# Optimization experiments

Measured on AMD Instinct MI355X. Metric: run time of the kernel, lower is better.

The kernel has to match this reference:

```python
import math
import jax
import jax.numpy as jnp
from jax import lax


D_MODEL = 1024
BATCH = 8
SEQ = 4096
DEPTH = 2

GRID_W = 64
CTX_LEN = 256
N_BRANCH = 3
MIX_W = 512
SHORT_CONV = 4
DN_H = 4
DN_DK = 128
DN_DV = MIX_W // DN_H
DN_W = DN_H * DN_DK
DN_CHUNK = 64
LRU_W = MIX_W
LRU_G = 8
LRU_BS = LRU_W // LRU_G
LRU_C = 8.0
DA_H = 4
DA_D = 64
DA_DV = MIX_W // DA_H
DA_QW = DA_H * 2 * DA_D
ATTN_BLOCK = 128
ROPE_BASE = 10000.0
ROPE_NF = DA_D // 4
D_FF = -(-8 * D_MODEL // (3 * 256)) * 256
SPLIT = (DN_W, DN_W, DN_H * DN_DV, DN_H * DN_DV, 2 * DN_H, 2 * DN_H, LRU_W, LRU_W, DA_QW, DA_QW, DA_H * DA_DV, N_BRANCH * D_MODEL)
IN_COLS = sum(SPLIT)


def rmsnorm(x, w, eps=1e-6):
    xf = x.astype(jnp.float32)
    y = xf * lax.rsqrt(jnp.mean(xf * xf, axis=-1, keepdims=True) + eps) * w.astype(jnp.float32)
    return y.astype(x.dtype)


def l2norm(x, eps=1e-6):
    xf = x.astype(jnp.float32)
    return xf * lax.rsqrt(jnp.sum(xf * xf, axis=-1, keepdims=True) + eps)


def modulate(h, shift, scale):
    return h * (1.0 + scale[:, None]) + shift[:, None]


def split_cols(p):
    out, start = [], 0
    for size in SPLIT:
        out.append(p[..., start:start + size])
        start += size
    return out


def flip_t(t):
    return jnp.flip(t, axis=1)


def ident_t(t):
    return t


def centred_dwconv(x, w):
    K = w.shape[0]
    left = (K - 1) // 2
    T = x.shape[1]
    xp = jnp.pad(x, ((0, 0), (left, K - 1 - left), (0, 0)))
    y = xp[:, 0:T] * w[0]
    for j in range(1, K):
        y = y + xp[:, j:j + T] * w[j]
    return y


def axial_angles(n_tokens):
    rows = n_tokens // GRID_W
    row = jnp.repeat(jnp.arange(rows, dtype=jnp.float32), GRID_W)
    col = jnp.tile(jnp.arange(GRID_W, dtype=jnp.float32), rows)
    inv = ROPE_BASE ** (-jnp.arange(ROPE_NF, dtype=jnp.float32) / ROPE_NF)
    return jnp.stack([row[:, None] * inv, col[:, None] * inv], axis=1)


def rope_2d(x, rope_cs):
    cos, sin = rope_cs
    B, T, H, Dh = x.shape
    xr = x.astype(jnp.float32).reshape(B, T, H, 2, 2, Dh // 4)
    x1, x2 = xr[..., 0, :], xr[..., 1, :]
    cos = cos[None, :, None]
    sin = sin[None, :, None]
    out = jnp.stack([x1 * cos - x2 * sin, x2 * cos + x1 * sin], axis=-2)
    return out.reshape(B, T, H, Dh).astype(x.dtype)


def gated_delta_chunked(q, k, v, g, beta, s0):
    B, T, H, DK = q.shape
    DV = v.shape[-1]
    C = DN_CHUNK
    N = T // C

    def to_chunks(t):
        t = t.astype(jnp.float32).reshape((B, N, C, H) + t.shape[3:])
        return jnp.moveaxis(t, (1, 3), (0, 2))

    q = to_chunks(q) * (DK ** -0.5)
    k = to_chunks(k)
    v = to_chunks(v)
    beta = to_chunks(beta)
    g = jnp.cumsum(to_chunks(g), axis=-1)
    incl = jnp.tril(jnp.ones((C, C), dtype=bool))
    strict = jnp.tril(jnp.ones((C, C), dtype=bool), -1)
    diff = g[..., :, None] - g[..., None, :]
    decay = jnp.where(incl, jnp.exp(jnp.where(incl, diff, 0.0)), 0.0)
    kb = k * beta[..., None]
    lower = jnp.where(strict, jnp.einsum('nbhid,nbhjd->nbhij', kb, k) * decay, 0.0)
    a_mat = lower + jnp.eye(C, dtype=jnp.float32)
    w = lax.linalg.triangular_solve(a_mat, kb * jnp.exp(g)[..., None], left_side=True, lower=True, unit_diagonal=True)
    u = lax.linalg.triangular_solve(a_mat, v * beta[..., None], left_side=True, lower=True, unit_diagonal=True)
    qk = jnp.where(incl, jnp.einsum('nbhid,nbhjd->nbhij', q, k) * decay, 0.0)
    q_in = q * jnp.exp(g)[..., None]
    k_out = k * jnp.exp(g[..., -1:] - g)[..., None]
    g_end = jnp.exp(g[..., -1])

    def step(s, inp):
        q_n, w_n, u_n, qk_n, ko_n, ge_n = inp
        v_new = u_n - jnp.einsum('bhck,bhkv->bhcv', w_n, s)
        o = jnp.einsum('bhck,bhkv->bhcv', q_n, s) + jnp.einsum('bhij,bhjv->bhiv', qk_n, v_new)
        s = s * ge_n[..., None, None] + jnp.einsum('bhck,bhcv->bhkv', ko_n, v_new)
        return s, o

    s_fin, o = lax.scan(step, s0.astype(jnp.float32), (q_in, w, u, qk, k_out, g_end))
    o = jnp.moveaxis(o, (0, 2), (1, 3)).reshape(B, T, H, DV)
    return o, s_fin


def deltanet_branch(pc, pl, conv_w, a_log, dt_bias, out_norm, need_ctx):
    def prep(q, k, v, a, b):
        B, T, _ = q.shape
        qkv = jax.nn.silu(centred_dwconv(jnp.concatenate([q, k, v], axis=-1), conv_w))
        q, k, v = jnp.split(qkv, [DN_W, 2 * DN_W], axis=-1)
        q = l2norm(q.reshape(B, T, DN_H, DN_DK))
        k = l2norm(k.reshape(B, T, DN_H, DN_DK))
        v = v.reshape(B, T, DN_H, DN_DV)
        g = -jnp.exp(a_log.astype(jnp.float32)) * jax.nn.softplus(a.reshape(B, T, 2, DN_H).astype(jnp.float32) + dt_bias.astype(jnp.float32))
        bt = jax.nn.sigmoid(b.reshape(B, T, 2, DN_H).astype(jnp.float32))
        return q, k, v, g, bt

    qc, kc, vc, gc, bc = prep(pc[0], pc[1], pc[2], pc[4], pc[5])
    ql, kl, vl, gl, bl = prep(pl[0], pl[1], pl[2], pl[4], pl[5])
    B = ql.shape[0]
    outs_c, outs_l = [], []
    for d in range(2):
        f = flip_t if d else ident_t
        s0 = jnp.zeros((B, DN_H, DN_DK, DN_DV), jnp.float32)
        oc, s_ctx = gated_delta_chunked(f(qc), f(kc), f(vc), f(gc[:, :, d]), f(bc[:, :, d]), s0)
        ol, _ = gated_delta_chunked(f(ql), f(kl), f(vl), f(gl[:, :, d]), f(bl[:, :, d]), s_ctx)
        outs_c.append(f(oc))
        outs_l.append(f(ol))

    def finish(o, z):
        B, T = z.shape[:2]
        o = rmsnorm(o, out_norm) * jax.nn.silu(z.reshape(B, T, DN_H, DN_DV).astype(jnp.float32))
        return o.reshape(B, T, DN_H * DN_DV).astype(z.dtype)

    y_l = finish(outs_l[0] + outs_l[1], pl[3])
    y_c = finish(outs_c[0] + outs_c[1], pc[3]) if need_ctx else None
    return y_c, y_l


def rglru_coeffs(xb, wa, ba, wi, bi, lam):
    B, T, W = xb.shape
    xg = xb.reshape(B, T, LRU_G, LRU_BS)
    r = jax.nn.sigmoid((jnp.einsum('btgi,gij->btgj', xg, wa).reshape(B, T, W) + ba).astype(jnp.float32))
    i = jax.nn.sigmoid((jnp.einsum('btgi,gij->btgj', xg, wi).reshape(B, T, W) + bi).astype(jnp.float32))
    log_a = -LRU_C * r * jax.nn.softplus(-lam.astype(jnp.float32))
    a = jnp.exp(log_a)
    b = jnp.sqrt(1.0 - jnp.exp(2.0 * log_a)) * (i * xb.astype(jnp.float32))
    return a, b


def linear_scan(a, b, h0):
    def combine(e1, e2):
        a1, b1 = e1
        a2, b2 = e2
        return a1 * a2, a2 * b1 + b2
    a_cum, b_cum = lax.associative_scan(combine, (a, b), axis=1)
    return b_cum + a_cum * h0[:, None, :]


def rglru_branch(pc, pl, conv_w, conv_b, wa, ba, wi, bi, lam, need_ctx):
    xc = centred_dwconv(pc[0], conv_w) + conv_b
    xl = centred_dwconv(pl[0], conv_w) + conv_b
    B = xl.shape[0]
    hs_c, hs_l = [], []
    for d in range(2):
        f = flip_t if d else ident_t
        a, b = rglru_coeffs(f(xc), wa[d], ba[d], wi[d], bi[d], lam[d])
        h_c = linear_scan(a, b, jnp.zeros((B, LRU_W), jnp.float32))
        a, b = rglru_coeffs(f(xl), wa[d], ba[d], wi[d], bi[d], lam[d])
        h_l = linear_scan(a, b, h_c[:, -1])
        hs_c.append(f(h_c))
        hs_l.append(f(h_l))

    def finish(h, y):
        return (h * jax.nn.gelu(y.astype(jnp.float32))).astype(y.dtype)

    y_l = finish(hs_l[0] + hs_l[1], pl[1])
    y_c = finish(hs_c[0] + hs_c[1], pc[1]) if need_ctx else None
    return y_c, y_l


def diff_attend(q1, q2, k1, k2, v, lam):
    scale = DA_D ** -0.5
    s1 = jnp.einsum('bqhd,bkhd->bhqk', q1.astype(jnp.float32), k1) * scale
    s2 = jnp.einsum('bqhd,bkhd->bhqk', q2.astype(jnp.float32), k2) * scale
    p = jax.nn.softmax(s1, axis=-1) - lam * jax.nn.softmax(s2, axis=-1)
    return jnp.einsum('bhqk,bkhv->bqhv', p, v)


def diffattn_branch(pc, pl, rope_cs, lam_vecs, sub_norm, lam_init, need_ctx):
    def heads(q, k, v):
        B, T, _ = q.shape
        q = q.reshape(B, T, DA_H, 2, DA_D)
        k = k.reshape(B, T, DA_H, 2, DA_D)
        return q[..., 0, :], q[..., 1, :], k[..., 0, :], k[..., 1, :], v.reshape(B, T, DA_H, DA_DV)

    q1c, q2c, k1c, k2c, vc = heads(pc[0], pc[1], pc[2])
    q1l, q2l, k1l, k2l, vl = heads(pl[0], pl[1], pl[2])
    q1l = rope_2d(q1l, rope_cs)
    q2l = rope_2d(q2l, rope_cs)
    k1l = rope_2d(k1l, rope_cs)
    k2l = rope_2d(k2l, rope_cs)
    lv = lam_vecs.astype(jnp.float32)
    lam = jnp.exp(jnp.sum(lv[0] * lv[1])) - jnp.exp(jnp.sum(lv[2] * lv[3])) + lam_init
    k1c32, k2c32, vc32 = k1c.astype(jnp.float32), k2c.astype(jnp.float32), vc.astype(jnp.float32)
    k1 = jnp.concatenate([k1c32, k1l.astype(jnp.float32)], axis=1)
    k2 = jnp.concatenate([k2c32, k2l.astype(jnp.float32)], axis=1)
    v = jnp.concatenate([vc32, vl.astype(jnp.float32)], axis=1)
    B, T = q1l.shape[:2]
    nb = T // ATTN_BLOCK

    def blocks(t):
        return jnp.moveaxis(t.reshape(B, nb, ATTN_BLOCK, DA_H, DA_D), 1, 0)

    o_l = lax.map(lambda qq: diff_attend(qq[0], qq[1], k1, k2, v, lam), (blocks(q1l), blocks(q2l)))
    o_l = jnp.moveaxis(o_l, 0, 1).reshape(B, T, DA_H, DA_DV)

    def finish(o, like):
        o = rmsnorm(o, sub_norm, 1e-5) * (1.0 - lam_init)
        return o.reshape(o.shape[0], o.shape[1], DA_H * DA_DV).astype(like.dtype)

    y_l = finish(o_l, pl[2])
    if need_ctx:
        y_c = finish(diff_attend(q1c, q2c, k1c32, k2c32, vc32, lam), pc[2])
    else:
        y_c = None
    return y_c, y_l


def merge_branches(ya, yb, yc, gate_logits, w_branch, w_out):
    B, T, _ = ya.shape
# ... rest of the reference not shown
```

## Files before the change

kernel.hip:

```cpp
#include <hip/hip_runtime.h>
#include <hip/hip_cooperative_groups.h>
#include <cstdio>
#include <cstdint>
namespace cg = cooperative_groups;

#ifndef MEGA
#define MEGA 1
#endif

typedef unsigned short bf16_t;
typedef short bf16x8 __attribute__((ext_vector_type(8)));
typedef float f32x4 __attribute__((ext_vector_type(4)));
typedef unsigned u32x4 __attribute__((ext_vector_type(4)));
typedef unsigned u32x2 __attribute__((ext_vector_type(2)));
#define DEV __device__ __forceinline__

constexpr int D = 1024, NB = 8, SEQ = 4096, CTXL = 256, SB = 4352, MR = NB * SB, PW = 4096, DFF = 2816;
constexpr int C_DNQ = 0, C_DNK = 512, C_DNV = 1024, C_DNZ = 1536, C_LX = 2048, C_LG = 2560, C_DAQ = 3072, C_DAK = 3584;
constexpr int NIN = 4736;
constexpr int GLD = 80;

enum { I_X = 0, I_C, I_CTX, I_CCTX, I_WMOD, I_BMOD, I_NMIX, I_NFFN, I_WIN, I_DNCONV, I_DNALOG, I_DNDT, I_DNNORM, I_LCW, I_LCB,
       I_LWA, I_LBA, I_LWI, I_LBI, I_LLAM, I_DALAM, I_DANORM, I_WBR, I_WOUT, I_WFG, I_WFU, I_WFD, I_NFIN };

constexpr size_t al256(size_t x) { return (x + 255) & ~(size_t)255; }
constexpr size_t O_CTL = 0;
constexpr size_t O_MOD = 4096;
constexpr size_t O_ROPE = al256(O_MOD + (size_t)2 * 9 * 6144 * 4);
constexpr size_t O_WT = al256(O_ROPE + 64 * 16 * 2 * 4);
constexpr size_t W_IN = 0, W_GATE = W_IN + (size_t)NIN * 1024, W_BR = W_GATE + (size_t)3072 * 1024, W_OUT = W_BR + (size_t)3 * 1024 * 512,
                 W_GU = W_OUT + (size_t)1024 * 1024, W_DN = W_GU + (size_t)5632 * 1024, W_END = W_DN + (size_t)1024 * 2816;
constexpr size_t O_HCTX = al256(O_WT + W_END * 2);
constexpr size_t O_U = al256(O_HCTX + (size_t)2048 * 1024 * 4);
constexpr size_t O_P = al256(O_U + (size_t)MR * 1024 * 2);
constexpr size_t O_AB = al256(O_P + (size_t)MR * PW * 2);
constexpr size_t O_TA = al256(O_AB + (size_t)MR * 16 * 4);
constexpr size_t O_TA2 = al256(O_TA + (size_t)MR * 512 * 2);
constexpr size_t O_VT = al256(O_TA2 + (size_t)MR * 512 * 2);
constexpr size_t WS_END = al256(O_VT + (size_t)MR * 512 * 2);

constexpr int LDS_BYTES = 140 * 1024;

struct Params {
    const float* in[28];
    float* out;
    unsigned char* ws;
};

DEV int get_tid() { int t = threadIdx.x; asm volatile("" : "+v"(t)); return t; }
DEV float bf2f(bf16_t h) { return __uint_as_float(((unsigned)h) << 16); }
DEV bf16_t f2bf(float f) { unsigned u = __float_as_uint(f); u += 0x7fffu + ((u >> 16) & 1u); return (bf16_t)(u >> 16); }
typedef float f32x2_ __attribute__((ext_vector_type(2)));
typedef __bf16 bf16x2_ __attribute__((ext_vector_type(2)));
DEV unsigned pack2(float a, float b) { const f32x2_ v = {a, b}; return __builtin_bit_cast(unsigned, __builtin_convertvector(v, bf16x2_)); }
DEV float sigm(float x) { return __builtin_amdgcn_rcpf(1.f + __expf(-x)); }
DEV float silu(float x) { return x * __builtin_amdgcn_rcpf(1.f + __expf(-x)); }
DEV float softplus(float x) { return x > 20.f ? x : log1pf(expf(x)); }
DEV float softplus_fast(float x) { const float e = __expf(x); return x > 15.f ? x : (e < 0.01f ? e * (1.f - e * (0.5f - e * 0.33333333f)) : __logf(1.f + e)); }
DEV float gelu_tanh(float x) { float u = 0.7978845608028654f * (x + 0.044715f * x * x * x); float t = 1.f - 2.f * __builtin_amdgcn_rcpf(1.f + __expf(2.f * u)); return 0.5f * x * (1.f + t); }
DEV f32x4 mfma16(bf16x8 a, bf16x8 b, f32x4 c) { return __builtin_amdgcn_mfma_f32_16x16x32_bf16(a, b, c, 0, 0, 0); }
DEV void mfma16a(f32x4& c, bf16x8 a, bf16x8 b) { asm volatile("v_mfma_f32_16x16x32_bf16 %0, %1, %2, %0" : "+a"(c) : "v"(a), "v"(b)); }
DEV float lo16(unsigned v) { return __uint_as_float(v << 16); }
DEV float hi16(unsigned v) { return __uint_as_float(v & 0xffff0000u); }

DEV bf16_t* wsb(const Params& p, size_t off) { return (bf16_t*)(p.ws + off); }
DEV float* wsf(const Params& p, size_t off) { return (float*)(p.ws + off); }
DEV float* hrow(const Params& p, int r) { int b = r / SB, s = r - b * SB; return s < CTXL ? wsf(p, O_HCTX) + (size_t)(b * CTXL + s) * D : p.out + (size_t)(b * SEQ + s - CTXL) * D; }
DEV const float* xrow(const Params& p, int r) { int b = r / SB, s = r - b * SB; return s < CTXL ? p.in[I_CTX] + (size_t)(b * CTXL + s) * D : p.in[I_X] + (size_t)(b * SEQ + s - CTXL) * D; }
DEV int modrow(int r) { int b = r / SB, s = r - b * SB; return s < CTXL ? 8 : b; }

template <int MT, int NT>
DEV void gemm_core(const bf16_t* __restrict__ A, int lda, const bf16_t* __restrict__ Bt, int ldb, int K, f32x4 (&acc)[MT][NT], bf16_t* smem_) {
    constexpr int SA = 32 * MT * GLD, SBB = 32 * NT * GLD;
    bf16_t* sA = smem_; bf16_t* sB = smem_ + 2 * SA;
    const int tid = get_tid(), lane = tid & 63, wv = tid >> 6, wr = wv >> 1, wc = wv & 1, l15 = lane & 15, quad = lane >> 4;
    const int lr = tid >> 3, lc = (tid & 7) * 8;
    u32x4 ra0[MT], rb0[NT], ra1[MT], rb1[NT];
    const bf16_t* Ap = A + (size_t)lr * lda + lc;
    const bf16_t* Bp = Bt + (size_t)lr * ldb + lc;
    const int nk = K >> 6;
#define GLOAD(RA, RB, KT) { const int ko_ = (KT) * 64; _Pragma("unroll") for (int i = 0; i < MT; ++i) RA[i] = *(const u32x4*)(Ap + (size_t)(32 * i) * lda + ko_); \
                            _Pragma("unroll") for (int i = 0; i < NT; ++i) RB[i] = *(const u32x4*)(Bp + (size_t)(32 * i) * ldb + ko_); }
#define LSTORE(RA, RB, BUF) { _Pragma("unroll") for (int i = 0; i < MT; ++i) *(u32x4*)(sA + (BUF) * SA + (lr + 32 * i) * GLD + lc) = RA[i]; \
                              _Pragma("unroll") for (int i = 0; i < NT; ++i) *(u32x4*)(sB + (BUF) * SBB + (lr + 32 * i) * GLD + lc) = RB[i]; }
#define COMPUTE(BUF) { _Pragma("unroll") for (int ks = 0; ks < 2; ++ks) { bf16x8 af[MT], bfr[NT]; \
        _Pragma("unroll") for (int mt = 0; mt < MT; ++mt) af[mt] = *(const bf16x8*)(sA + (BUF) * SA + (wr * MT * 16 + mt * 16 + l15) * GLD + ks * 32 + quad * 8); \
        _Pragma("unroll") for (int nt = 0; nt < NT; ++nt) bfr[nt] = *(const bf16x8*)(sB + (BUF) * SBB + (wc * NT * 16 + nt * 16 + l15) * GLD + ks * 32 + quad * 8); \
        _Pragma("unroll") for (int mt = 0; mt < MT; ++mt) _Pragma("unroll") for (int nt = 0; nt < NT; ++nt) mfma16a(acc[mt][nt], bfr[nt], af[mt]); } }
    GLOAD(ra0, rb0, 0);
    GLOAD(ra1, rb1, 1);
    __syncthreads();
    LSTORE(ra0, rb0, 0);
    GLOAD(ra0, rb0, 2);
    __syncthreads();
    int kt = 0;
#pragma unroll 1
    for (; kt + 4 < nk; kt += 2) {
        COMPUTE(0);
        LSTORE(ra1, rb1, 1);
        GLOAD(ra1, rb1, kt + 3);
        __syncthreads();
        COMPUTE(1);
        LSTORE(ra0, rb0, 0);
        GLOAD(ra0, rb0, kt + 4);
        __syncthreads();
    }
    COMPUTE(0);
    LSTORE(ra1, rb1, 1);
    GLOAD(ra1, rb1, kt + 3);
    __syncthreads();
    COMPUTE(1);
    LSTORE(ra0, rb0, 0);
    __syncthreads();
    COMPUTE(0);
    LSTORE(ra1, rb1, 1);
    __syncthreads();
    COMPUTE(1);
    __syncthreads();
#undef GLOAD
#undef LSTORE
#undef COMPUTE
    static_assert(NT == 4, "the accumulator fence is written for NT == 4");
#pragma unroll
    for (int mt = 0; mt < MT; ++mt) {
        if (mt == 0) asm volatile("s_nop 15\n\ts_nop 15" : "+a"(acc[mt][0]), "+a"(acc[mt][1]), "+a"(acc[mt][2]), "+a"(acc[mt][3]));
        else asm volatile("s_nop 0" : "+a"(acc[mt][0]), "+a"(acc[mt][1]), "+a"(acc[mt][2]), "+a"(acc[mt][3]));
    }
}
template <int MT, int NT>
DEV void gemm_core1(const bf16_t* __restrict__ A, int lda, const bf16_t* __restrict__ Bt, int ldb, int K, f32x4 (&acc)[MT][NT], bf16_t* sA, bf16_t* sB) {
    const int tid = get_tid(), lane = tid & 63, wv = tid >> 6, wr = wv >> 1, wc = wv & 1, l15 = lane & 15, quad = lane >> 4;
    const int lr = tid >> 3, lc = (tid & 7) * 8;
    u32x4 ra[MT], rb[NT];
    const bf16_t* Ap = A + (size_t)lr * lda + lc;
    const bf16_t* Bp = Bt + (size_t)lr * ldb + lc;
#pragma unroll
    for (int i = 0; i < MT; ++i) ra[i] = *(const u32x4*)(Ap + (size_t)(32 * i) * lda);
#pragma unroll
    for (int i = 0; i < NT; ++i) rb[i] = *(const u32x4*)(Bp + (size_t)(32 * i) * ldb);
    const int nk = K >> 6;
    for (int kt = 0; kt < nk; ++kt) {
        __syncthreads();
#pragma unroll
        for (int i = 0; i < MT; ++i) *(u32x4*)(sA + (lr + 32 * i) * GLD + lc) = ra[i];
#pragma unroll
        for (int i = 0; i < NT; ++i) *(u32x4*)(sB + (lr + 32 * i) * GLD + lc) = rb[i];
        __syncthreads();
        if (kt + 1 < nk) {
            const int ko = (kt + 1) * 64;
#pragma unroll
            for (int i = 0; i < MT; ++i) ra[i] = *(const u32x4*)(Ap + (size_t)(32 * i) * lda + ko);
#pragma unroll
            for (int i = 0; i < NT; ++i) rb[i] = *(const u32x4*)(Bp + (size_t)(32 * i) * ldb + ko);
        }
#pragma unroll
        for (int ks = 0; ks < 2; ++ks) {
            bf16x8 af[MT], bfr[NT];
#pragma unroll
            for (int mt = 0; mt < MT; ++mt) af[mt] = *(const bf16x8*)(sA + (wr * MT * 16 + mt * 16 + l15) * GLD + ks * 32 + quad * 8);
#pragma unroll
            for (int nt = 0; nt < NT; ++nt) bfr[nt] = *(const bf16x8*)(sB + (wc * NT * 16 + nt * 16 + l15) * GLD + ks * 32 + quad * 8);
#pragma unroll
            for (int mt = 0; mt < MT; ++mt)
#pragma unroll
                for (int nt = 0; nt < NT; ++nt) mfma16a(acc[mt][nt], bfr[nt], af[mt]);
        }
    }
    static_assert(NT == 4, "the accumulator fence is written for NT == 4");
#pragma unroll
    for (int mt = 0; mt < MT; ++mt) {
        if (mt == 0) asm volatile("s_nop 15\n\ts_nop 15" : "+a"(acc[mt][0]), "+a"(acc[mt][1]), "+a"(acc[mt][2]), "+a"(acc[mt][3]));
        else asm volatile("s_nop 0" : "+a"(acc[mt][0]), "+a"(acc[mt][1]), "+a"(acc[mt][2]), "+a"(acc[mt][3]));
    }
}
template <int MT, int NT>
DEV void zero_acc(f32x4 (&acc)[MT][NT]) {
#pragma unroll
    for (int mt = 0; mt < MT; ++mt)
#pragma unroll
        for (int nt = 0; nt < NT; ++nt) acc[mt][nt] = (f32x4){0.f, 0.f, 0.f, 0.f};
}

DEV void phase_mod(const Params& p, unsigned char* smem) {
    float* s_s = (float*)smem;
    float* red = s_s + 9 * 1024;
    const int tid = get_tid();
    bool loaded = false;
    for (int it = blockIdx.x; it < 2 * 96; it += gridDim.x) {
        if (!loaded) {
            for (int e = tid; e < 9 * 1024; e += 256) { float v = e < 8192 ? p.in[I_C][e] : p.in[I_CCTX][e - 8192]; s_s[e] = silu(v); }
            loaded = true;
        }
        __syncthreads();
        const int l = it / 96, cg_ = it % 96, cq = tid & 63, kq = tid >> 6, col = cg_ * 64 + cq;
        float acc[9];
#pragma unroll
        for (int r = 0; r < 9; ++r) acc[r] = 0.f;
        const float* wp = p.in[I_WMOD] + ((size_t)l * 1024 + kq * 256) * 6144 + col;
#pragma unroll 8
        for (int k = 0; k < 256; ++k) {
            float wv = wp[(size_t)k * 6144];
#pragma unroll
            for (int r = 0; r < 9; ++r) acc[r] += s_s[r * 1024 + kq * 256 + k] * wv;
        }
#pragma unroll
        for (int r = 0; r < 9; ++r) red[(kq * 9 + r) * 64 + cq] = acc[r];
        __syncthreads();
        for (int e = tid; e < 9 * 64; e += 256) {
            int r = e >> 6, c2 = e & 63;
            float v = red[(0 * 9 + r) * 64 + c2] + red[(1 * 9 + r) * 64 + c2] + red[(2 * 9 + r) * 64 + c2] + red[(3 * 9 + r) * 64 + c2];
            wsf(p, O_MOD)[((size_t)l * 9 + r) * 6144 + cg_ * 64 + c2] = v + p.in[I_BMOD][l * 6144 + cg_ * 64 + c2];
        }
        __syncthreads();
    }
}
DEV void phase_rope(const Params& p) {
    if (blockIdx.x == (gridDim.x - 1)) {
        for (int e = threadIdx.x; e < 1024; e += 256) {
            int pos = e >> 4, i = e & 15;
            float inv = powf(10000.f, -(float)i / 16.f);
            float ang = (float)pos * inv;
            float n = rintf(ang * 0.15915494309189535f);
            float r = fmaf(-n, 6.28125f, ang);
            r = fmaf(-n, 1.9353071795864769e-3f, r);
            wsf(p, O_ROPE)[e * 2] = cosf(r);
            wsf(p, O_ROPE)[e * 2 + 1] = sinf(r);
        }
    }
}
DEV void wconv_tile(const float* src0, const float* src1, int lds_, int K, bf16_t* dst, int kind, int kt, int nt, bf16_t* tile) {
    const int tid = get_tid();
    const int kk = tid >> 2, grp = tid & 3;
    const int n0 = nt * 64, k0 = kt * 64;
    const int ng = n0 + grp * 16;
    const float* src = src0; int sc;
    if (kind == 0) { sc = ng < 2048 ? ng : (ng < 4608 ? ng + 16 : (ng < 4624 ? 2048 : -1)); }
    else if (kind == 1) { sc = 4624 + ng; }
    else if (kind == 2) { sc = ng; }
    else { int gd = ng >> 4; src = (gd & 1) ? src1 : src0; sc = (gd >> 1) * 16; }
    __syncthreads();
    if (sc >= 0) {
        const float4* sp = (const float4*)(src + (size_t)(k0 + kk) * lds_ + sc);
#pragma unroll
        for (int q = 0; q < 4; ++q) { float4 v = sp[q]; int e = grp * 16 + q * 4;
            tile[(e + 0) * GLD + kk] = f2bf(v.x); tile[(e + 1) * GLD + kk] = f2bf(v.y); tile[(e + 2) * GLD + kk] = f2bf(v.z); tile[(e + 3) * GLD + kk] = f2bf(v.w); }
    } else {
#pragma unroll
        for (int e = 0; e < 16; ++e) tile[(grp * 16 + e) * GLD + kk] = 0;
    }
    __syncthreads();
    const int n = tid >> 2, kseg = (tid & 3) * 16;
    u32x4 a = *(const u32x4*)(tile + n * GLD + kseg), b = *(const u32x4*)(tile + n * GLD + kseg + 8);
    bf16_t* dp = dst + (size_t)(n0 + n) * K + k0 + kseg;
    *(u32x4*)dp = a; *(u32x4*)(dp + 8) = b;
}
DEV void phase_wconv(const Params& p, int l, unsigned char* smem) {
    bf16_t* tile = (bf16_t*)smem;
    bf16_t* W = wsb(p, O_WT);
    constexpr int T0 = 74 * 16, T1 = T0 + 48 * 16, T2 = T1 + 3 * 16 * 8, T3 = T2 + 16 * 16, T4 = T3 + 88 * 16, T5 = T4 + 16 * 44;
    for (int t = blockIdx.x; t < T5; t += gridDim.x) {
        if (t < T0) { wconv_tile(p.in[I_WIN] + (size_t)l * 1024 * 7696, nullptr, 7696, 1024, W + W_IN, 0, t % 16, t / 16, tile); }
        else if (t < T1) { int u = t - T0; wconv_tile(p.in[I_WIN] + (size_t)l * 1024 * 7696, nullptr, 7696, 1024, W + W_GATE, 1, u % 16, u / 16, tile); }
        else if (t < T2) { int u = t - T1; int n = u / 128, v = u % 128; wconv_tile(p.in[I_WBR] + ((size_t)l * 3 + n) * 512 * 1024, nullptr, 1024, 512, W + W_BR + (size_t)n * 1024 * 512, 2, v % 8, v / 8, tile); }
        else if (t < T3) { int u = t - T2; wconv_tile(p.in[I_WOUT] + (size_t)l * 1024 * 1024, nullptr, 1024, 1024, W + W_OUT, 2, u % 16, u / 16, tile); }
        else if (t < T4) { int u = t - T3; wconv_tile(p.in[I_WFG] + (size_t)l * 1024 * DFF, p.in[I_WFU] + (size_t)l * 1024 * DFF, DFF, 1024, W + W_GU, 3, u % 16, u / 16, tile); }
        else { int u = t - T4; wconv_tile(p.in[I_WFD] + (size_t)l * DFF * 1024, nullptr, 1024, DFF, W + W_DN, 2, u % 44, u / 44, tile); }
    }
}

DEV void norm_row(const Params& p, int l, int which, bool first, int r, int lane) {
    const float* h = first ? xrow(p, r) : hrow(p, r);
    const float* nw = p.in[which ? I_NFFN : I_NMIX] + l * D;
    const float* md = wsf(p, O_MOD) + ((size_t)l * 9 + modrow(r)) * 6144 + (which ? 3 * D : 0);
    float4 v[4]; float ss = 0.f;
#pragma unroll
    for (int i = 0; i < 4; ++i) { v[i] = *(const float4*)(h + i * 256 + lane * 4); ss += v[i].x * v[i].x + v[i].y * v[i].y + v[i].z * v[i].z + v[i].w * v[i].w; }
#pragma unroll
    for (int o = 32; o >= 1; o >>= 1) ss += __shfl_xor(ss, o);
    const float rstd = rsqrtf(ss * (1.f / D) + 1e-6f);
    bf16_t* up = wsb(p, O_U) + (size_t)r * D;
#pragma unroll
    for (int i = 0; i < 4; ++i) {
        const int c = i * 256 + lane * 4;
        float4 w4 = *(const float4*)(nw + c), sh = *(const float4*)(md + c), sc = *(const float4*)(md + D + c);
        float a = v[i].x * rstd * w4.x * (1.f + sc.x) + sh.x, b = v[i].y * rstd * w4.y * (1.f + sc.y) + sh.y;
        float c2 = v[i].z * rstd * w4.z * (1.f + sc.z) + sh.z, d = v[i].w * rstd * w4.w * (1.f + sc.w) + sh.w;
        u32x2 o; o.x = pack2(a, b); o.y = pack2(c2, d);
        *(u32x2*)(up + c) = o;
    }
}
DEV void phase_norm(const Params& p, int l, int which, bool first, bool skip_ctx) {
    const int tid_ = get_tid(); const int lane = tid_ & 63, wv = tid_ >> 6;
    for (int r = blockIdx.x * 4 + wv; r < MR; r += gridDim.x * 4) {
        if (skip_ctx && (r % SB) < CTXL) continue;
        norm_row(p, l, which, first, r, lane);
    }
}
DEV void phase_fin_norm(const Params& p, int l, bool first, bool skip_ctx) {
    const int tid_ = get_tid(); const int lane = tid_ & 63, wv = tid_ >> 6;
    const float* dnn = p.in[I_DNNORM] + l * 128;
    for (int r = blockIdx.x * 4 + wv; r < MR; r += gridDim.x * 4) {
        if (skip_ctx && (r % SB) < CTXL) continue;
        norm_row(p, l, 0, first, r, lane);
        bf16_t* ta = wsb(p, O_TA) + (size_t)r * 512 + lane * 8;
        const bf16_t* tb = wsb(p, O_TA2) + (size_t)r * 512 + lane * 8;
        const bf16_t* zz = wsb(p, O_P) + (size_t)r * PW + C_DNZ + lane * 8;
        u32x4 a = *(const u32x4*)ta, b = *(const u32x4*)tb, z = *(const u32x4*)zz;
        float o[8]; float ss = 0.f;
#pragma unroll
        for (int i = 0; i < 4; ++i) { o[2 * i] = lo16(a[i]) + lo16(b[i]); o[2 * i + 1] = hi16(a[i]) + hi16(b[i]); ss += o[2 * i] * o[2 * i] + o[2 * i + 1] * o[2 * i + 1]; }
#pragma unroll
        for (int of = 8; of >= 1; of >>= 1) ss += __shfl_xor(ss, of);
        const float rstd = rsqrtf(ss * (1.f / 128.f) + 1e-6f);
        const int dv0 = (lane & 15) * 8;
        u32x4 y;
#pragma unroll
        for (int i = 0; i < 4; ++i) {
            float y0 = o[2 * i] * rstd * dnn[dv0 + 2 * i] * silu(lo16(z[i]));
            float y1 = o[2 * i + 1] * rstd * dnn[dv0 + 2 * i + 1] * silu(hi16(z[i]));
            y[i] = pack2(y0, y1);
        }
        *(u32x4*)ta = y;
    }
}
DEV void phase_final(const Params& p) {
    const int tid_ = get_tid(); const int lane = tid_ & 63, wv = tid_ >> 6;
    const float* nw = p.in[I_NFIN];
    for (int r = blockIdx.x * 4 + wv; r < NB * SEQ; r += gridDim.x * 4) {
        float* h = p.out + (size_t)r * D;
        float4 v[4]; float ss = 0.f;
// ... 2317 lines not shown
                    const int s = dir ? base + 63 - i : base + i;
                    TO[(orow0 + s) * 512 + hh * 128 + nt * 16 + l15] = f2bf(o[j]);
                }
#pragma unroll
                for (int mt = 0; mt < 2; ++mt) { u32x2 sv; sv.x = pack2(Sacc[mt][nt][0], Sacc[mt][nt][1]); sv.y = pack2(Sacc[mt][nt][2], Sacc[mt][nt][3]);
                    *(u32x2*)(St_s + (nt * 16 + l15) * 136 + wv * 32 + mt * 16 + quad * 4) = sv; }
            }
        }
        if (n + 1 < 68) DN_PREFETCH(n + 1, 2, 3);
    }
}

#undef DN_PREFETCH
DEV void lru_item(const Params& p, int l, int item, unsigned char* smem) {
    const int g = item & 7, b = item >> 3;
    bf16_t* Wt_s = (bf16_t*)smem;
    bf16_t* xbh_s = Wt_s + 2 * 128 * 72;
    float* xbf_s = (float*)(smem + 36864 + 18432);
    float* a_s = xbf_s + 2 * 64 * 65;
    float* cw_s = a_s + 2 * 64 * 65;
    const int tid = get_tid(), lane = tid & 63, wv = tid >> 6, l15 = lane & 15, quad = lane >> 4;
    bf16_t* P = wsb(p, O_P);
    bf16_t* HF = wsb(p, O_U);
    __syncthreads();
    for (int e = tid; e < 320; e += 256) cw_s[e] = e < 256 ? p.in[I_LCW][((size_t)l * 4 + (e >> 6)) * 512 + g * 64 + (e & 63)] : p.in[I_LCB][l * 512 + g * 64 + (e - 256)];
    for (int e = tid; e < 2 * 4096; e += 256) {
        const int d = e >> 12, ch = (e >> 6) & 63, j = e & 63;
        const size_t wi_ = (((size_t)l * 2 + d) * 8 + g) * 4096 + ch * 64 + j;
        Wt_s[(d * 128 + j) * 72 + ch] = f2bf(p.in[I_LWA][wi_]);
        Wt_s[(d * 128 + 64 + j) * 72 + ch] = f2bf(p.in[I_LWI][wi_]);
    }
    float ba_[2][4], bi_[2][4], sp_[2][4];
#pragma unroll
    for (int d = 0; d < 2; ++d)
#pragma unroll
        for (int nt = 0; nt < 4; ++nt) {
            const int ch = (l * 2 + d) * 512 + g * 64 + nt * 16 + l15;
            ba_[d][nt] = p.in[I_LBA][ch]; bi_[d][nt] = p.in[I_LBI][ch]; sp_[d][nt] = softplus(-p.in[I_LLAM][ch]);
        }
    float hc = 0.f;
    const int i = tid >> 2, seg = tid & 3, j0 = seg * 16;
#pragma unroll 1
    for (int n = 0; n < 68; ++n) {
        const int cf = n, cb = chunk_of(1, n);
        __syncthreads();
#pragma unroll
        for (int d = 0; d < 2; ++d) {
            const int c = d ? cb : cf;
            const int seg_lo = c < 4 ? 0 : CTXL, seg_hi = c < 4 ? CTXL : SB;
            const int s = d ? c * 64 + 63 - i : c * 64 + i;
            float v[16];
#pragma unroll
            for (int e = 0; e < 16; ++e) v[e] = cw_s[256 + j0 + e];
#pragma unroll
            for (int j = 0; j < 4; ++j) {
                const int ss = s + j - 1;
                if (ss >= seg_lo && ss < seg_hi) {
                    const u32x4* src = (const u32x4*)(P + ((size_t)b * SB + ss) * PW + C_LX + g * 64 + j0);
                    const float* cw = cw_s + j * 64 + j0;
#pragma unroll
                    for (int q = 0; q < 2; ++q) { u32x4 x = src[q];
#pragma unroll
                        for (int e = 0; e < 4; ++e) { v[q * 8 + 2 * e] += cw[q * 8 + 2 * e] * lo16(x[e]); v[q * 8 + 2 * e + 1] += cw[q * 8 + 2 * e + 1] * hi16(x[e]); } }
                }
            }
            u32x4 h0, h1;
#pragma unroll
            for (int e = 0; e < 4; ++e) { h0[e] = pack2(v[2 * e], v[2 * e + 1]); h1[e] = pack2(v[8 + 2 * e], v[8 + 2 * e + 1]); }
            *(u32x4*)(xbh_s + (d * 64 + i) * 72 + j0) = h0; *(u32x4*)(xbh_s + (d * 64 + i) * 72 + j0 + 8) = h1;
#pragma unroll
            for (int e = 0; e < 16; ++e) xbf_s[(d * 64 + i) * 65 + j0 + e] = v[e];
        }
        __syncthreads();
#pragma unroll
        for (int d = 0; d < 2; ++d) {
            f32x4 acc[8];
#pragma unroll
            for (int nt = 0; nt < 8; ++nt) acc[nt] = (f32x4){0.f, 0.f, 0.f, 0.f};
            bf16x8 af[2];
#pragma unroll
            for (int ks = 0; ks < 2; ++ks) af[ks] = *(const bf16x8*)(xbh_s + (d * 64 + wv * 16 + l15) * 72 + ks * 32 + quad * 8);
#pragma unroll
            for (int nt = 0; nt < 8; ++nt)
#pragma unroll
                for (int ks = 0; ks < 2; ++ks) { bf16x8 bw = *(const bf16x8*)(Wt_s + (d * 128 + nt * 16 + l15) * 72 + ks * 32 + quad * 8); acc[nt] = mfma16(af[ks], bw, acc[nt]); }
#pragma unroll
            for (int nt = 0; nt < 4; ++nt)
#pragma unroll
                for (int jj = 0; jj < 4; ++jj) {
                    const int idx = (d * 64 + wv * 16 + quad * 4 + jj) * 65 + nt * 16 + l15;
                    const float r = sigm(acc[nt][jj] + ba_[d][nt]), ig = sigm(acc[nt + 4][jj] + bi_[d][nt]);
                    const float la = -8.f * r * sp_[d][nt];
                    a_s[idx] = expf(la);
                    xbf_s[idx] = sqrtf(fmaxf(1.f - expf(2.f * la), 0.f)) * (ig * xbf_s[idx]);
                }
        }
        __syncthreads();
        if (wv < 2) {
            const int o = wv * 64 * 65 + lane;
#pragma unroll 16
            for (int r = 0; r < 64; ++r) { hc = a_s[o + r * 65] * hc + xbf_s[o + r * 65]; xbf_s[o + r * 65] = hc; }
        }
        __syncthreads();
#pragma unroll
        for (int d = 0; d < 2; ++d) {
            const int c = d ? cb : cf;
            const int s = d ? c * 64 + 63 - i : c * 64 + i;
            const bool second = d ? (cb < n) : ((cf < 4 ? 3 - cf : 71 - cf) < n);
            const size_t row = (size_t)b * SB + s;
            const float* hp = xbf_s + (d * 64 + i) * 65 + j0;
            bf16_t* hf = HF + row * 512 + g * 64 + j0;
            if (!second) {
                u32x4 o0, o1;
#pragma unroll
                for (int e = 0; e < 4; ++e) { o0[e] = pack2(hp[2 * e], hp[2 * e + 1]); o1[e] = pack2(hp[8 + 2 * e], hp[8 + 2 * e + 1]); }
                *(u32x4*)hf = o0; *(u32x4*)(hf + 8) = o1;
            } else {
                bf16_t* gp = P + row * PW + C_LG + g * 64 + j0;
                u32x4 f0 = *(const u32x4*)hf, f1 = *(const u32x4*)(hf + 8), g0 = *(const u32x4*)gp, g1 = *(const u32x4*)(gp + 8), o0, o1;
#pragma unroll
                for (int e = 0; e < 4; ++e) {
                    o0[e] = pack2((lo16(f0[e]) + hp[2 * e]) * gelu_tanh(lo16(g0[e])), (hi16(f0[e]) + hp[2 * e + 1]) * gelu_tanh(hi16(g0[e])));
                    o1[e] = pack2((lo16(f1[e]) + hp[8 + 2 * e]) * gelu_tanh(lo16(g1[e])), (hi16(f1[e]) + hp[8 + 2 * e + 1]) * gelu_tanh(hi16(g1[e])));
                }
                *(u32x4*)gp = o0; *(u32x4*)(gp + 8) = o1;
            }
        }
    }
}

DEV void att_item(const Params& p, int l, int b, int h, int qt, float lam_init, unsigned char* smem) {
    bf16_t* K_s = (bf16_t*)smem;
    bf16_t* V_s = (bf16_t*)(smem + 2 * 17408);
    const int tid = get_tid(), lane = tid & 63, wv = tid >> 6, l15 = lane & 15, quad = lane >> 4;
    bf16_t* P = wsb(p, O_P);
    const bf16_t* VT = wsb(p, O_VT) + (size_t)(b * 4 + h) * 128 * SB;
    const int nt_keys = (qt < 2 ? CTXL : SB) / 64;
    float lam;
    {
        const float* lv = p.in[I_DALAM] + l * 256;
        float s1 = lv[lane] * lv[64 + lane], s2 = lv[128 + lane] * lv[192 + lane];
#pragma unroll
        for (int o = 32; o >= 1; o >>= 1) { s1 += __shfl_xor(s1, o); s2 += __shfl_xor(s2, o); }
        lam = expf(s1) - expf(s2) + lam_init;
    }
    bf16x8* Qst = (bf16x8*)(smem + 71680) + (wv * 8) * 64 + lane;
#pragma unroll
    for (int qg = 0; qg < 2; ++qg) {
        const bf16_t* qp = P + ((size_t)b * SB + qt * 128 + wv * 32 + qg * 16 + l15) * PW + C_DAQ + h * 128;
#pragma unroll
        for (int wh = 0; wh < 2; ++wh)
#pragma unroll
            for (int ks = 0; ks < 2; ++ks) Qst[(wh * 4 + qg * 2 + ks) * 64] = *(const bf16x8*)(qp + wh * 64 + ks * 32 + quad * 8);
    }
    f32x4 O[2][8][2];
    float mrun[2][2], lrun[2][2];
#pragma unroll
    for (int wh = 0; wh < 2; ++wh)
#pragma unroll
        for (int qg = 0; qg < 2; ++qg) { mrun[wh][qg] = -1e30f; lrun[wh][qg] = 0.f;
#pragma unroll
            for (int dg = 0; dg < 8; ++dg) O[wh][dg][qg] = (f32x4){0.f, 0.f, 0.f, 0.f}; }
    const int kr = tid >> 2, kseg = (tid & 3) * 32;
    const int kpos = ((kr >> 5) * 2 + ((kr & 7) >> 2)) * 16 + ((kr & 31) >> 3) * 4 + (kr & 3);
    const bf16_t* kg_ = P + ((size_t)b * SB + kr) * PW + C_DAK + h * 128 + kseg;
    const int vr = tid >> 1, vh = (tid & 1) * 32;
    const bf16_t* vg_ = VT + (size_t)vr * SB + vh;
    u32x4 kreg[4], vreg[4];
#pragma unroll
    for (int i = 0; i < 4; ++i) { kreg[i] = *(const u32x4*)(kg_ + i * 8); vreg[i] = *(const u32x4*)(vg_ + i * 8); }
    __syncthreads();
#pragma unroll
    for (int i = 0; i < 4; ++i) { *(u32x4*)(K_s + kpos * 136 + kseg + i * 8) = kreg[i]; *(u32x4*)(V_s + vr * 72 + vh + i * 8) = vreg[i]; }
    __syncthreads();
    const float L2E = 1.4426950408889634f;
#pragma unroll 1
    for (int t = 0; t < nt_keys; ++t) {
        const bf16_t* Kb = K_s + (t & 1) * (64 * 136);
        const bf16_t* Vb = V_s + (t & 1) * (128 * 72);
        if (t + 1 < nt_keys) {
#pragma unroll
            for (int i = 0; i < 4; ++i) { kreg[i] = *(const u32x4*)(kg_ + (size_t)(t + 1) * 64 * PW + i * 8); vreg[i] = *(const u32x4*)(vg_ + (t + 1) * 64 + i * 8); }
        }
#pragma unroll
        for (int wh = 0; wh < 2; ++wh) {
            f32x4 S[4][2];
#pragma unroll
            for (int kg = 0; kg < 4; ++kg) { S[kg][0] = (f32x4){0.f, 0.f, 0.f, 0.f}; S[kg][1] = (f32x4){0.f, 0.f, 0.f, 0.f}; }
#pragma unroll
            for (int ks = 0; ks < 2; ++ks)
#pragma unroll
                for (int kg = 0; kg < 4; ++kg) {
                    bf16x8 kf = *(const bf16x8*)(Kb + (kg * 16 + l15) * 136 + wh * 64 + ks * 32 + quad * 8);
                    S[kg][0] = mfma16(kf, Qst[(wh * 4 + 0 + ks) * 64], S[kg][0]);
                    S[kg][1] = mfma16(kf, Qst[(wh * 4 + 2 + ks) * 64], S[kg][1]);
                }
            bf16x8 Pf[2][2];
#pragma unroll
            for (int qg = 0; qg < 2; ++qg) {
                float mx = -1e30f;
#pragma unroll
                for (int kg = 0; kg < 4; ++kg)
#pragma unroll
                    for (int j = 0; j < 4; ++j) mx = fmaxf(mx, S[kg][qg][j]);
                mx = fmaxf(mx, __shfl_xor(mx, 16)); mx = fmaxf(mx, __shfl_xor(mx, 32));
                mx *= L2E;
                if (__builtin_amdgcn_ballot_w64(mx > mrun[wh][qg] + 8.f) != 0ull) {
                    const float mnew = fmaxf(mrun[wh][qg], mx);
                    const float alpha = __builtin_amdgcn_exp2f(mrun[wh][qg] - mnew);
                    mrun[wh][qg] = mnew;
                    lrun[wh][qg] *= alpha;
#pragma unroll
                    for (int dg = 0; dg < 8; ++dg)
#pragma unroll
                        for (int j = 0; j < 4; ++j) O[wh][dg][qg][j] *= alpha;
                }
                const float mref = mrun[wh][qg];
                float ps = 0.f;
#pragma unroll
                for (int kg = 0; kg < 4; ++kg)
#pragma unroll
                    for (int j = 0; j < 4; ++j) { float pv = __builtin_amdgcn_exp2f(S[kg][qg][j] * L2E - mref); ps += pv; S[kg][qg][j] = pv; }
                lrun[wh][qg] += ps;
#pragma unroll
                for (int s_ = 0; s_ < 2; ++s_) {
                    u32x4 pk; pk[0] = pack2(S[2 * s_][qg][0], S[2 * s_][qg][1]); pk[1] = pack2(S[2 * s_][qg][2], S[2 * s_][qg][3]);
                    pk[2] = pack2(S[2 * s_ + 1][qg][0], S[2 * s_ + 1][qg][1]); pk[3] = pack2(S[2 * s_ + 1][qg][2], S[2 * s_ + 1][qg][3]);
                    Pf[qg][s_] = __builtin_bit_cast(bf16x8, pk);
                }
            }
#pragma unroll
            for (int dg = 0; dg < 8; ++dg)
#pragma unroll
                for (int s_ = 0; s_ < 2; ++s_) {
                    bf16x8 vf = *(const bf16x8*)(Vb + (dg * 16 + l15) * 72 + s_ * 32 + quad * 8);
                    O[wh][dg][0] = mfma16(vf, Pf[0][s_], O[wh][dg][0]);
                    O[wh][dg][1] = mfma16(vf, Pf[1][s_], O[wh][dg][1]);
                }
        }
        if (t + 1 < nt_keys) {
            bf16_t* Kn = K_s + ((t + 1) & 1) * (64 * 136); bf16_t* Vn = V_s + ((t + 1) & 1) * (128 * 72);
#pragma unroll
            for (int i = 0; i < 4; ++i) { *(u32x4*)(Kn + kpos * 136 + kseg + i * 8) = kreg[i]; *(u32x4*)(Vn + vr * 72 + vh + i * 8) = vreg[i]; }
        }
        __syncthreads();
    }
    const float* dnw = p.in[I_DANORM] + l * 128;
#pragma unroll
    for (int qg = 0; qg < 2; ++qg) {
        float l1 = lrun[0][qg], l2 = lrun[1][qg];
        l1 += __shfl_xor(l1, 16); l1 += __shfl_xor(l1, 32); l2 += __shfl_xor(l2, 16); l2 += __shfl_xor(l2, 32);
        const float i1 = 1.f / l1, i2 = lam / l2;
        float ss = 0.f;
#pragma unroll
        for (int dg = 0; dg < 8; ++dg)
#pragma unroll
            for (int j = 0; j < 4; ++j) { float o = O[0][dg][qg][j] * i1 - O[1][dg][qg][j] * i2; O[0][dg][qg][j] = o; ss += o * o; }
        ss += __shfl_xor(ss, 16); ss += __shfl_xor(ss, 32);
        const float rstd = rsqrtf(ss * (1.f / 128.f) + 1e-5f) * (1.f - lam_init);
        bf16_t* op = P + ((size_t)b * SB + qt * 128 + wv * 32 + qg * 16 + l15) * PW + C_DAQ + h * 128;
#pragma unroll
        for (int dg = 0; dg < 8; ++dg) {
            const int dv0 = dg * 16 + quad * 4;
            u32x2 o; o.x = pack2(O[0][dg][qg][0] * rstd * dnw[dv0], O[0][dg][qg][1] * rstd * dnw[dv0 + 1]);
            o.y = pack2(O[0][dg][qg][2] * rstd * dnw[dv0 + 2], O[0][dg][qg][3] * rstd * dnw[dv0 + 3]);
            *(u32x2*)(op + dv0) = o;
        }
    }
}

DEV void phase_mix(const Params& p, int l, unsigned char* smem) {
    const bool need_ctx = l == 0;
    const float lam_init = l == 0 ? 0.2f : 0.35550906759096926f;
    unsigned* ctr = (unsigned*)(p.ws + O_CTL) + l;
    unsigned* actr = (unsigned*)(p.ws + O_CTL) + 16 + l * 8;
    __shared__ int s_item;
    const int nqt = need_ctx ? 34 : 32;
    auto next = [&](unsigned* c) -> int {
        __syncthreads();
        if (threadIdx.x == 0) s_item = (int)atomicAdd(c, 1u);
        __syncthreads();
        return __builtin_amdgcn_readfirstlane(s_item);
    };
    int it = next(ctr);
#pragma unroll 1
    while (it < 64) { dn_item(p, l, it, smem); it = next(ctr); }
#pragma unroll 1
    while (it < 128) { lru_item(p, l, it - 64, smem); it = next(ctr); }
    const int myx = blockIdx.x & 7;
#pragma unroll 1
    for (int k = 0; k < 8; ++k) {
        const int x = (myx + k) & 7;
        it = next(actr + x);
#pragma unroll 1
        while (it < 4 * nqt) {
            const int bh = x + 8 * (it / nqt), idx = it % nqt;
            const int qt = idx < 32 ? idx + 2 : idx - 32;
            att_item(p, l, bh >> 2, bh & 3, qt, lam_init, smem);
            it = next(actr + x);
        }
    }
}

constexpr int NPHASE = 1 + 2 * 9 + 1;
DEV void run_phase(const Params& p, int ph, unsigned char* smem) {
    if (ph == 0) { phase_mod(p, smem); phase_rope(p); __syncthreads(); phase_wconv(p, 0, smem); return; }
    if (ph == NPHASE - 1) { phase_final(p); return; }
    const int l = (ph - 1) / 9, q = (ph - 1) % 9;
    const bool first = l == 0, lat = l == 1;
    const bf16_t* W = wsb(p, O_WT);
    switch (q) {
        case 0: if (l == 1) phase_wconv(p, 1, smem); phase_norm(p, l, 0, first, false); break;
        case 1: phase_g1(p, smem); break;
        case 2: phase_mix(p, l, smem); break;
        case 3: phase_fin_norm(p, l, first, lat); break;
        case 4: phase_gate(p, lat, smem); break;
        case 5: phase_resid(p, l, wsb(p, O_U), D, W + W_OUT, 1024, 2, first, lat, smem); break;
        case 6: phase_norm(p, l, 1, false, lat); break;
        case 7: phase_gu(p, lat, smem); break;
        case 8: phase_resid(p, l, wsb(p, O_P), PW, W + W_DN, DFF, 5, false, lat, smem); break;
    }
}

#if MEGA
__global__ void __launch_bounds__(256) mega_kernel(Params p) {
    extern __shared__ __align__(16) unsigned char smem[];
    cg::grid_group grid = cg::this_grid();
    phase_mod(p, smem); phase_rope(p); __syncthreads(); phase_wconv(p, 0, smem);
    grid.sync();
    const bf16_t* W = wsb(p, O_WT);
#pragma unroll
    for (int l = 0; l < 2; ++l) {
        const bool first = l == 0, lat = l == 1;
        if (l == 1) phase_wconv(p, 1, smem);
        phase_norm(p, l, 0, first, false);
        grid.sync();
        phase_g1(p, smem);
        grid.sync();
        phase_mix(p, l, smem);
        grid.sync();
        phase_fin_norm(p, l, first, lat);
        grid.sync();
        phase_gate(p, lat, smem);
        grid.sync();
        phase_merge(p, lat, smem);
        grid.sync();
        phase_resid(p, l, wsb(p, O_U), D, W + W_OUT, 1024, 2, first, lat, smem);
        grid.sync();
        phase_norm(p, l, 1, false, lat);
        grid.sync();
        phase_gu(p, lat, smem);
        grid.sync();
        phase_resid(p, l, wsb(p, O_P), PW, W + W_DN, DFF, 5, false, lat, smem);
        grid.sync();
    }
    phase_final(p);
}
#else
__global__ void __launch_bounds__(256) phase_kernel(Params p, int ph) {
    extern __shared__ __align__(16) unsigned char smem[];
    run_phase(p, ph, smem);
}
#endif

extern "C" void kernel_launch(void* const* d_in, const int* in_sizes, int n_in, void* d_out, int out_size, void* d_ws, size_t ws_size, hipStream_t stream) {
    static int grid = 0;
    if (grid == 0) {
        if (n_in != 28 || ws_size < WS_END) { fprintf(stderr, "kernel_launch: unexpected n_in %d or ws_size %zu < %zu\n", n_in, ws_size, (size_t)WS_END); grid = -1; return; }
        int dev = 0, cus = 0, per_cu = 0;
        hipGetDevice(&dev);
        hipDeviceGetAttribute(&cus, hipDeviceAttributeMultiprocessorCount, dev);
#if MEGA
        hipFuncSetAttribute((const void*)mega_kernel, hipFuncAttributeMaxDynamicSharedMemorySize, LDS_BYTES);
        hipOccupancyMaxActiveBlocksPerMultiprocessor(&per_cu, (const void*)mega_kernel, 256, LDS_BYTES);
#else
        hipFuncSetAttribute((const void*)phase_kernel, hipFuncAttributeMaxDynamicSharedMemorySize, LDS_BYTES);
        hipOccupancyMaxActiveBlocksPerMultiprocessor(&per_cu, (const void*)phase_kernel, 256, LDS_BYTES);
#endif
        if (per_cu < 1) per_cu = 1;
        grid = cus * per_cu;
        fprintf(stderr, "kernel_launch: grid %d (%d CUs x %d)\n", grid, cus, per_cu);
    }
    if (grid < 0) return;
    hipMemsetAsync((char*)d_ws + O_CTL, 0, 4096, stream);
    Params p{};
    for (int i = 0; i < 28; ++i) p.in[i] = (const float*)d_in[i];
    p.out = (float*)d_out; p.ws = (unsigned char*)d_ws;
#if MEGA
    void* args[] = {&p};
    hipError_t e = hipLaunchCooperativeKernel((const void*)mega_kernel, dim3(grid), dim3(256), args, LDS_BYTES, stream);
    if (e != hipSuccess) fprintf(stderr, "cooperative launch failed: %s (grid %d)\n", hipGetErrorString(e), grid);
#else
    for (int ph = 0; ph < NPHASE; ++ph) hipLaunchKernelGGL(phase_kernel, dim3(grid), dim3(256), LDS_BYTES, stream, p, ph);
#endif
}
```

Before: 8.141 ms.

## Replace cooperative grid.sync with hierarchical per-XCD atomic barrier

```diff
diff --git a/kernel.hip b/kernel.hip
--- a/kernel.hip
+++ b/kernel.hip
@@ -25,7 +25,8 @@
 
 constexpr size_t al256(size_t x) { return (x + 255) & ~(size_t)255; }
 constexpr size_t O_CTL = 0;
-constexpr size_t O_MOD = 4096;
+constexpr size_t O_BAR = 4096;
+constexpr size_t O_MOD = 4096 + 16384;
 constexpr size_t O_ROPE = al256(O_MOD + (size_t)2 * 9 * 6144 * 4);
 constexpr size_t O_WT = al256(O_ROPE + 64 * 16 * 2 * 4);
 constexpr size_t W_IN = 0, W_GATE = W_IN + (size_t)NIN * 1024, W_BR = W_GATE + (size_t)3072 * 1024, W_OUT = W_BR + (size_t)3 * 1024 * 512,
@@ -2949,6 +2950,68 @@
     }
 }
 
+#define XB_TMO      128
+#define XB_XCNT(j)  (256  + 64 * (j))
+#define XB_XSUB(j)  (1280 + 64 * (j))
+#define XB_XGEN(j)  (2304 + 64 * (j))
+#define XB_TOP      3328
+#define XB_TOPGEN   3392
+#define XCD_BAR_WORDS 3456
+#define XB_SPIN_CAP (1u << 18)
+#define LAS __attribute__((address_space(3)))
+DEV unsigned xb_ld(unsigned* p)              { return __hip_atomic_load(p, __ATOMIC_RELAXED, __HIP_MEMORY_SCOPE_AGENT); }
+DEV unsigned xb_add(unsigned* p, unsigned v) { return __hip_atomic_fetch_add(p, v, __ATOMIC_RELAXED, __HIP_MEMORY_SCOPE_AGENT); }
+DEV unsigned xb_xcc_id() { return (unsigned)__builtin_amdgcn_s_getreg((3 << 11) | 20) & 0xFu; }
+#define XB_SPIN(cond, bar) do { unsigned _sp = 0; while (cond) { __builtin_amdgcn_s_sleep(1); \
+    if ((++_sp & 255u) == 0u) { if (xb_ld(&(bar)[XB_TMO])) break; if (_sp > XB_SPIN_CAP) { atomicAdd(&(bar)[XB_TMO], 1u); break; } } } } while (0)
+struct XcdBarrier { unsigned* bar; unsigned x; volatile LAS unsigned* st; };
+DEV XcdBarrier xcd_barrier_post(unsigned* bar, volatile LAS unsigned* st) {
+    XcdBarrier b; b.bar = bar; b.x = xb_xcc_id(); b.st = st;
+    if (threadIdx.x == 0) (void)xb_add(&bar[XB_XCNT(b.x)], 1u);
+    return b;
+}
+DEV void xcd_barrier_complete(unsigned* bar, unsigned x, unsigned& nloc, unsigned& nx) {
+    const unsigned G = gridDim.x * gridDim.y * gridDim.z;
+    unsigned sum, cnt, mine, sp = 0u;
+    for (;;) {
+        sum = 0u; cnt = 0u; mine = 0u;
+#pragma unroll
+        for (unsigned j = 0; j < 16; ++j) { const unsigned c = xb_ld(&bar[XB_XCNT(j)]); sum += c; cnt += (c > 0u) ? 1u : 0u; mine = (j == x) ? c : mine; }
+        if (sum == G) break;
+        __builtin_amdgcn_s_sleep(1);
+        if ((++sp & 255u) == 0u) { if (xb_ld(&bar[XB_TMO])) break; if (sp > XB_SPIN_CAP) { atomicAdd(&bar[XB_TMO], 1u); break; } }
+    }
+    nloc = mine > 0u ? mine : 1u; nx = cnt > 0u ? cnt : 1u;
+}
+DEV void xcd_barrier(const XcdBarrier& b) {
+    asm volatile("s_waitcnt vmcnt(0)" ::: "memory");
+    __syncthreads();
+    if (threadIdx.x == 0) {
+        unsigned* bar = b.bar;
+        __builtin_amdgcn_s_waitcnt(0);
+        unsigned nloc = b.st[0], nx = b.st[1];
+        if (nloc == 0u) { xcd_barrier_complete(bar, b.x, nloc, nx); b.st[0] = nloc; b.st[1] = nx; }
+        const unsigned old = xb_add(&bar[XB_XSUB(b.x)], 1u);
+        const unsigned gen = old / nloc;
+        if (old + 1u == (gen + 1u) * nloc) {
+            __builtin_amdgcn_fence(__ATOMIC_RELEASE, "agent");
+            asm volatile("s_waitcnt vmcnt(0)" ::: "memory");
+            const unsigned og = xb_add(&bar[XB_TOP], 1u);
+            const unsigned tg = og / nx;
+            if (og + 1u == (tg + 1u) * nx) xb_add(&bar[XB_TOPGEN], 1u);
+            else XB_SPIN(xb_ld(&bar[XB_TOPGEN]) == tg, bar);
+            __builtin_amdgcn_fence(__ATOMIC_ACQUIRE, "agent");
+            xb_add(&bar[XB_XGEN(b.x)], 1u);
+            asm volatile("s_waitcnt vmcnt(0)" ::: "memory");
+        } else {
+            XB_SPIN(xb_ld(&bar[XB_XGEN(b.x)]) == gen, bar);
+            __builtin_amdgcn_fence(__ATOMIC_ACQUIRE, "agent");
+            asm volatile("s_waitcnt vmcnt(0)" ::: "memory");
+        }
+    }
+    __syncthreads();
+}
+
 constexpr int NPHASE = 1 + 2 * 9 + 1;
 DEV void run_phase(const Params& p, int ph, unsigned char* smem) {
     if (ph == 0) { phase_mod(p, smem); phase_rope(p); __syncthreads(); phase_wconv(p, 0, smem); return; }
@@ -2973,6 +3036,10 @@
 __global__ void __launch_bounds__(256) mega_kernel(Params p) {
     extern __shared__ __align__(16) unsigned char smem[];
     cg::grid_group grid = cg::this_grid();
+    __shared__ uint4 xb_words;
+    if (threadIdx.x == 0) xb_words = make_uint4(0u, 0u, 0u, 0u);
+    __syncthreads();
+    const XcdBarrier xb = xcd_barrier_post((unsigned*)(p.ws + O_BAR), (volatile LAS unsigned*)&xb_words);
     phase_mod(p, smem); phase_rope(p); __syncthreads(); phase_wconv(p, 0, smem);
     grid.sync();
     const bf16_t* W = wsb(p, O_WT);
@@ -2981,25 +3048,25 @@
         const bool first = l == 0, lat = l == 1;
         if (l == 1) phase_wconv(p, 1, smem);
         phase_norm(p, l, 0, first, false);
-        grid.sync();
+        xcd_barrier(xb);
         phase_g1(p, smem);
-        grid.sync();
+        xcd_barrier(xb);
         phase_mix(p, l, smem);
-        grid.sync();
+        xcd_barrier(xb);
         phase_fin_norm(p, l, first, lat);
-        grid.sync();
+        xcd_barrier(xb);
         phase_gate(p, lat, smem);
-        grid.sync();
+        xcd_barrier(xb);
         phase_merge(p, lat, smem);
-        grid.sync();
+        xcd_barrier(xb);
         phase_resid(p, l, wsb(p, O_U), D, W + W_OUT, 1024, 2, first, lat, smem);
-        grid.sync();
+        xcd_barrier(xb);
         phase_norm(p, l, 1, false, lat);
-        grid.sync();
+        xcd_barrier(xb);
         phase_gu(p, lat, smem);
-        grid.sync();
+        xcd_barrier(xb);
         phase_resid(p, l, wsb(p, O_P), PW, W + W_DN, DFF, 5, false, lat, smem);
-        grid.sync();
+        xcd_barrier(xb);
     }
     phase_final(p);
 }
@@ -3029,7 +3096,7 @@
         fprintf(stderr, "kernel_launch: grid %d (%d CUs x %d)\n", grid, cus, per_cu);
     }
     if (grid < 0) return;
-    hipMemsetAsync((char*)d_ws + O_CTL, 0, 4096, stream);
+    hipMemsetAsync((char*)d_ws + O_CTL, 0, 4096 + 16384, stream);
     Params p{};
     for (int i = 0; i < 28; ++i) p.in[i] = (const float*)d_in[i];
     p.out = (float*)d_out; p.ws = (unsigned char*)d_ws;
```

After: 7.783 ms. -4.4%, faster.
